# Kernel optimization log

Hardware: AMD Instinct MI355X
Metric: run time of the kernel (lower is better)

The kernel has to match this reference:

```python
"""Hybrid decoder block with parallel head groups (Hymba-style integration).

Per layer (pre-RMSNorm everywhere, plain residual adds):
  x = x + 1/2 * SwiGLU_1(RMSNorm(x))                      # macaron half-step FFN
  h = RMSNorm(x); p = h @ W_in                            # one combined input projection
     p -> [u_A | v_A | z_B]
     A: chunked causal gMLP spatial gating  u * (W_s v + b), 8 heads, chunks of 128
     B: multi-scale causal pooling mixer, 4 channel groups, windows 2/4/8/16
  x = x + concat(A, B) @ W_out                            # one output projection
  x = x + 1/2 * SwiGLU_2(RMSNorm(x))                      # macaron half-step FFN
Final RMSNorm.

Inputs: x (BATCH, SEQ, D_MODEL) float32, per-layer params stacked on a leading DEPTH axis.
Output: (BATCH, SEQ, D_MODEL).
"""
import jax, jax.numpy as jnp
from jax import lax

D_MODEL = 1024
BATCH = 8
SEQ = 4096
DEPTH = 1

D_FF = 2816
D_MIX = D_MODEL
A_WIDTH = D_MIX // 2
A_HEADS = 8
A_HEAD_DIM = A_WIDTH // A_HEADS
CHUNK = 128
B_WIDTH = D_MIX - A_WIDTH
POOL_WINDOWS = (2, 4, 8, 16)
B_GROUPS = len(POOL_WINDOWS)
B_GROUP_DIM = B_WIDTH // B_GROUPS
IN_COLS = 2 * A_WIDTH + B_WIDTH
EPS = 1e-6


def rmsnorm(x, g):
    xf = x.astype(jnp.float32)
    r = lax.rsqrt(jnp.mean(xf * xf, axis=-1, keepdims=True) + EPS)
    return (xf * r).astype(x.dtype) * g


def swiglu(h, w_gate, w_up, w_down):
    return (jax.nn.silu(h @ w_gate) * (h @ w_up)) @ w_down


def gmlp_mixer(u, v, v_gain, w_s, b_s):
    bsz, seq, _ = u.shape
    u = jax.nn.gelu(u)
    v = jax.nn.gelu(v).reshape(bsz, seq, A_HEADS, A_HEAD_DIM)
    v = rmsnorm(v, v_gain.reshape(A_HEADS, A_HEAD_DIM))
    v = v.reshape(bsz, seq // CHUNK, CHUNK, A_HEADS, A_HEAD_DIM)
    causal = jnp.tril(jnp.ones((CHUNK, CHUNK), dtype=bool))
    w = jnp.where(causal[None], w_s, jnp.zeros_like(w_s))
    v = jnp.einsum('hts,bnshd->bnthd', w, v) + b_s.T[None, None, :, :, None]
    return u * v.reshape(bsz, seq, A_WIDTH)


def pool_mixer(z, w_pool, scale):
    bsz, seq, _ = z.shape
    zf = z.astype(jnp.float32)
    cs = jnp.concatenate([jnp.zeros((bsz, 1, B_WIDTH), jnp.float32),
                          jnp.cumsum(zf, axis=1)], axis=1)
    pos = jnp.arange(1, seq + 1, dtype=jnp.int32)
    outs = []
    for g, win in enumerate(POOL_WINDOWS):
        sl = slice(g * B_GROUP_DIM, (g + 1) * B_GROUP_DIM)
        c = cs[..., sl]
        upper = c[:, 1:]
        lower = jnp.concatenate([jnp.zeros((bsz, win - 1, B_GROUP_DIM), jnp.float32),
                                 c[:, :seq - win + 1]], axis=1)
        count = jnp.minimum(pos, win).astype(jnp.float32)[None, :, None]
        d = ((upper - lower) / count - zf[..., sl]).astype(z.dtype)
        outs.append(d @ w_pool[g])
    return jnp.concatenate(outs, axis=-1) * scale


def setup_inputs(seed: int = 0) -> dict:
    key = jax.random.key(seed)
    ks = jax.random.split(key, 20)
    f32 = jnp.float32
    L = DEPTH

    def nrm(k, shape, s):
        return jax.random.normal(k, shape, f32) * s

    def gain(k, shape):
        return 1.0 + 0.05 * jax.random.normal(k, shape, f32)

    return {
        "x": jax.random.normal(ks[0], (BATCH, SEQ, D_MODEL), f32),
        "ffn1_norm": gain(ks[1], (L, D_MODEL)),
        "ffn1_w_gate": nrm(ks[2], (L, D_MODEL, D_FF), D_MODEL ** -0.5),
        "ffn1_w_up": nrm(ks[3], (L, D_MODEL, D_FF), D_MODEL ** -0.5),
        "ffn1_w_down": nrm(ks[4], (L, D_FF, D_MODEL), D_FF ** -0.5),
        "mix_norm": gain(ks[5], (L, D_MODEL)),
        "w_in": nrm(ks[6], (L, D_MODEL, IN_COLS), D_MODEL ** -0.5),
        "gmlp_v_norm": gain(ks[7], (L, A_WIDTH)),
        "gmlp_w_s": nrm(ks[8], (L, A_HEADS, CHUNK, CHUNK), 0.5 * CHUNK ** -0.5),
        "gmlp_b_s": 1.0 + 0.1 * jax.random.normal(ks[9], (L, A_HEADS, CHUNK), f32),
        "pool_w": nrm(ks[10], (L, B_GROUPS, B_GROUP_DIM, B_GROUP_DIM), B_GROUP_DIM ** -0.5),
        "pool_scale": gain(ks[11], (L, B_WIDTH)),
        "w_out": nrm(ks[12], (L, D_MIX, D_MODEL), D_MIX ** -0.5),
        "ffn2_norm": gain(ks[13], (L, D_MODEL)),
        "ffn2_w_gate": nrm(ks[14], (L, D_MODEL, D_FF), D_MODEL ** -0.5),
        "ffn2_w_up": nrm(ks[15], (L, D_MODEL, D_FF), D_MODEL ** -0.5),
        "ffn2_w_down": nrm(ks[16], (L, D_FF, D_MODEL), D_FF ** -0.5),
        "final_norm": gain(ks[17], (D_MODEL,)),
    }


def reference(x, ffn1_norm, ffn1_w_gate, ffn1_w_up, ffn1_w_down, mix_norm, w_in,
              gmlp_v_norm, gmlp_w_s, gmlp_b_s, pool_w, pool_scale, w_out,
              ffn2_norm, ffn2_w_gate, ffn2_w_up, ffn2_w_down, final_norm):
    for l in range(DEPTH):
        x = x + 0.5 * swiglu(rmsnorm(x, ffn1_norm[l]), ffn1_w_gate[l], ffn1_w_up[l], ffn1_w_down[l])
        p = rmsnorm(x, mix_norm[l]) @ w_in[l]
        u_a = p[..., :A_WIDTH]
        v_a = p[..., A_WIDTH:2 * A_WIDTH]
        z_b = p[..., 2 * A_WIDTH:]
        y_a = gmlp_mixer(u_a, v_a, gmlp_v_norm[l], gmlp_w_s[l], gmlp_b_s[l])
        y_b = pool_mixer(z_b, pool_w[l], pool_scale[l])
        x = x + jnp.concatenate([y_a, y_b], axis=-1) @ w_out[l]
        x = x + 0.5 * swiglu(rmsnorm(x, ffn2_norm[l]), ffn2_w_gate[l], ffn2_w_up[l], ffn2_w_down[l])
    return rmsnorm(x, final_norm)
```

## Files before the change

### kernel.hip

```cpp
#include <hip/hip_runtime.h>
#include <hip/hip_cooperative_groups.h>
#include <cstdio>
#include <cstdint>
namespace cg = cooperative_groups;
#ifndef PHM
#define PHM 0x1ff
#endif
#ifndef PROBE_REP
#define PROBE_REP -1
#endif
#ifndef MK_LAUNCHES
#define MK_LAUNCHES 1
#endif
namespace pg8 {
#define PG8_LAS __attribute__((address_space(3)))
typedef unsigned short bf16_t;
typedef short bf16x8 __attribute__((ext_vector_type(8)));
typedef float f32x4 __attribute__((ext_vector_type(4)));
typedef unsigned u32x4 __attribute__((ext_vector_type(4)));
constexpr int BM = 256, BK = 64, HALF = 128, HTB = HALF * BK * 2  , STAGE_BYTES = 8 * HTB, NXCD = 8, WGM = 8;

__host__ __device__ __forceinline__ int lds_byte(int r, int c) { const int st = (r >> 4) * 2 + (c >> 5), rr = r & 15, cc = c & 31, ob = rr * 64 + cc * 2; return st * 1024 + (ob ^ (((ob >> 9) & 1) << 5)); }
__host__ __device__ __forceinline__ void stage_rc(int b, int& R, int& C) { const int st = b / 1024, sb = b % 1024, swz = sb ^ (((sb >> 9) & 1) << 5); R = (st >> 1) * 16 + swz / 64; C = (st & 1) * 32 + (swz % 64) / 2; }
__host__ __device__ __forceinline__ int perm32(int rho) { const int n = rho >> 4, i = rho & 15; return 8 * (i >> 2) + 4 * n + (i & 3); }

struct Unit { int pm, pn; };
struct Gemm { const bf16_t* A; const bf16_t* Bt; int M, N, K; };

struct StaticOrder {
    int nM, nN, nwg, G, c;
    __host__ __device__ void init(int M, int N, int G_, int c_) { nM = M / BM; nN = N / BM; nwg = nM * nN; G = G_; c = c_; }
    __host__ __device__ bool next(int i, Unit& u) const {
        const long L = (long)i * G + c; if (L >= nwg) return false;
        int wgid = (int)L; { const int q = nwg / NXCD, r = nwg % NXCD, xcd = wgid % NXCD, off = wgid / NXCD; wgid = (xcd < r ? xcd * (q + 1) : r * (q + 1) + (xcd - r) * q) + off; }
        const int nig = WGM * nN, gid = wgid / nig, fm = gid * WGM, gsz = (nM - fm) < WGM ? (nM - fm) : WGM;
        u.pm = fm + ((wgid % nig) % gsz); u.pn = (wgid % nig) / gsz; return true;
    }
    __device__ __forceinline__ void a_ready(const Unit&) const {}
    __device__ __forceinline__ void done(const Unit&) const {}
};
__device__ __forceinline__ unsigned cvt_pk_bf16(float lo, float hi) { unsigned r; asm volatile("v_cvt_pk_bf16_f32 %0, %1, %2" : "=v"(r) : "v"(lo), "v"(hi)); return r; }
template <class Epi, class Sched, bool ALIGN_EPI = false, bool SP2 = false>
__device__ __forceinline__ void gemm_phase(PG8_LAS unsigned char* lds, const Gemm g, const Sched& S, const Epi& E, const int tid) {
    const int wid = __builtin_amdgcn_readfirstlane(tid >> 6), lane = tid & 63, wr = wid >> 2, wc = wid & 3, fr = lane & 15, fq = lane >> 4;
    const int K = g.K, nt = K / BK;
    unsigned voffA[2], voffB[2];
#pragma unroll
    for (int i = 0; i < 2; ++i) { int R, C; stage_rc(tid * 16 + i * 8192, R, C); const int Rb = Epi::PERM ? ((R & ~31) + perm32(R & 31)) : R;
        voffA[i] = (unsigned)(R * K + C) * 2u; voffB[i] = (unsigned)(Rb * K + C) * 2u; }
    const size_t kstep = (size_t)(BK * 2);
    const size_t hstep = (size_t)HALF * K * 2;
    const size_t tstep = 2 * hstep;
    const unsigned ldsw = (unsigned)wid * 1024u;
    const int aoff = lds_byte(wr * 64 + fr, fq * 8), boff = lds_byte(wc * 32 + fr, fq * 8);
#define PG8_SA(b, h) (((b) * 2 + (h)) * HTB)
#define PG8_SB(b, h) ((4 + (b) * 2 + (h)) * HTB)
#define PG8_STAGE(bufoff, gbase, voff) do { _Pragma("unroll") for (int _i = 0; _i < 2; ++_i) \
        __builtin_amdgcn_global_load_lds((const unsigned*)((const char*)(gbase) + (voff)[_i]), (PG8_LAS unsigned*)(lds + (bufoff) + ldsw + _i * 8192), 16, 0, 0); } while (0)
#define PG8_LDA(dst, b, h) do { _Pragma("unroll") for (int m = 0; m < 4; ++m) _Pragma("unroll") for (int k = 0; k < 2; ++k) dst[m][k] = *(const PG8_LAS bf16x8*)(lds + PG8_SA(b, h) + aoff + m * 2048 + k * 1024); } while (0)
#define PG8_LDB(dst, b, h) do { _Pragma("unroll") for (int n = 0; n < 2; ++n) _Pragma("unroll") for (int k = 0; k < 2; ++k) dst[n][k] = *(const PG8_LAS bf16x8*)(lds + PG8_SB(b, h) + boff + n * 2048 + k * 1024); } while (0)
#define PG8_MMA(ai, bj, At, Bt) do { __builtin_amdgcn_s_setprio(1); _Pragma("unroll") for (int m = 0; m < 4; ++m) _Pragma("unroll") for (int n = 0; n < 2; ++n) _Pragma("unroll") for (int k = 0; k < 2; ++k) \
        acc[ai][bj][m][n] = __builtin_amdgcn_mfma_f32_16x16x32_bf16(Bt[n][k], At[m][k], acc[ai][bj][m][n], 0, 0, 0); __builtin_amdgcn_s_setprio(0); } while (0)
#define PG8_WAIT_V(n) asm volatile("s_waitcnt vmcnt(" #n ")" ::: "memory")
#define PG8_WAIT_L(n) asm volatile("s_waitcnt lgkmcnt(" #n ")" ::: "memory")
#define PG8_BAR __builtin_amdgcn_s_barrier()
#define PG8_SCHED __builtin_amdgcn_sched_barrier(0)
    Unit cur, nxt; int ui = 0;
    if (!S.next(0, cur)) return;
    f32x4 acc[2][2][4][2];
#pragma unroll
    for (int a = 0; a < 2; ++a)
#pragma unroll
        for (int b = 0; b < 2; ++b)
#pragma unroll
            for (int m = 0; m < 4; ++m)
#pragma unroll
                for (int n = 0; n < 2; ++n) acc[a][b][m][n] = (f32x4){0.f, 0.f, 0.f, 0.f};
    bf16x8 At[4][2], B0[2][2], B1[2][2];
    const char* cA = (const char*)g.A + (size_t)cur.pm * tstep; const char* cB = (const char*)g.Bt + (size_t)cur.pn * tstep;
    S.a_ready(cur);
    if constexpr (SP2) {
        PG8_STAGE(PG8_SB(0, 0), cB, voffB); PG8_STAGE(PG8_SB(0, 1), cB + hstep, voffB); PG8_STAGE(PG8_SA(0, 0), cA, voffA); PG8_STAGE(PG8_SA(0, 1), cA + hstep, voffA);
        if (wr == 1) PG8_BAR;
        PG8_WAIT_V(2); PG8_BAR;
        PG8_STAGE(PG8_SB(1, 0), cB + kstep, voffB); PG8_STAGE(PG8_SA(1, 0), cA + kstep, voffA); PG8_STAGE(PG8_SB(1, 1), cB + hstep + kstep, voffB);
        PG8_WAIT_V(6); PG8_BAR;
    } else {
        PG8_STAGE(PG8_SB(0, 0), cB, voffB); PG8_STAGE(PG8_SA(0, 0), cA, voffA); PG8_STAGE(PG8_SB(0, 1), cB + hstep, voffB); PG8_STAGE(PG8_SA(0, 1), cA + hstep, voffA);
        if (wr == 1) PG8_BAR;
        PG8_WAIT_V(4); PG8_BAR;
        PG8_STAGE(PG8_SB(1, 0), cB + kstep, voffB); PG8_STAGE(PG8_SA(1, 0), cA + kstep, voffA); PG8_STAGE(PG8_SB(1, 1), cB + hstep + kstep, voffB);
        PG8_WAIT_V(6); PG8_BAR;
    }
    for (;;) {
        const bool has_next = S.next(ui + 1, nxt);
        const char* nA = has_next ? (const char*)g.A + (size_t)nxt.pm * tstep : cA; const char* nB = has_next ? (const char*)g.Bt + (size_t)nxt.pn * tstep : cB;
        for (int t = 0; t < nt; t += 2) {
            const bool last = (t == nt - 2);
            const char* a1 = cA + (size_t)(t + 1) * kstep;
            const char* a2 = last ? nA : cA + (size_t)(t + 2) * kstep; const char* b2 = last ? nB : cB + (size_t)(t + 2) * kstep;
            const char* a3 = a2 + kstep; const char* b3 = b2 + kstep;
            if (last && has_next) S.a_ready(nxt);
            if constexpr (SP2) {
            PG8_LDB(B0, 0, 0); PG8_LDB(B1, 0, 1); PG8_SCHED; PG8_LDA(At, 0, 0); PG8_STAGE(PG8_SA(1, 1), a1 + hstep, voffA);
            PG8_WAIT_V(8); PG8_WAIT_L(0); PG8_BAR; PG8_MMA(0, 0, At, B0); PG8_MMA(0, 1, At, B1); PG8_BAR; PG8_SCHED;
            PG8_LDA(At, 0, 1); PG8_STAGE(PG8_SB(0, 0), b2, voffB); PG8_STAGE(PG8_SB(0, 1), b2 + hstep, voffB); PG8_STAGE(PG8_SA(0, 0), a2, voffA);
            PG8_WAIT_V(8); PG8_WAIT_L(0); PG8_BAR; PG8_MMA(1, 0, At, B0); PG8_MMA(1, 1, At, B1); PG8_BAR; PG8_SCHED;
            PG8_LDB(B0, 1, 0); PG8_LDB(B1, 1, 1); PG8_SCHED; PG8_LDA(At, 1, 0); PG8_STAGE(PG8_SA(0, 1), a2 + hstep, voffA);
            PG8_WAIT_V(8); PG8_WAIT_L(0); PG8_BAR; PG8_MMA(0, 0, At, B0); PG8_MMA(0, 1, At, B1); PG8_BAR; PG8_SCHED;
            PG8_LDA(At, 1, 1); PG8_STAGE(PG8_SB(1, 0), b3, voffB); PG8_STAGE(PG8_SB(1, 1), b3 + hstep, voffB); PG8_STAGE(PG8_SA(1, 0), a3, voffA);
            PG8_WAIT_V(8); PG8_WAIT_L(0); PG8_BAR; PG8_MMA(1, 0, At, B0); PG8_MMA(1, 1, At, B1); PG8_BAR; PG8_SCHED;
            } else {
            PG8_LDB(B0, 0, 0); PG8_SCHED; PG8_LDA(At, 0, 0); PG8_STAGE(PG8_SA(1, 1), a1 + hstep, voffA);
            PG8_WAIT_L(8); PG8_BAR; PG8_WAIT_L(0); PG8_MMA(0, 0, At, B0); PG8_BAR; PG8_SCHED;
            PG8_LDB(B1, 0, 1); PG8_STAGE(PG8_SB(0, 0), b2, voffB);
            PG8_BAR; PG8_WAIT_L(0); PG8_MMA(0, 1, At, B1); PG8_BAR;
            PG8_LDA(At, 0, 1); PG8_STAGE(PG8_SA(0, 0), a2, voffA);
            PG8_BAR; PG8_WAIT_L(0); PG8_MMA(1, 0, At, B0); PG8_BAR; PG8_SCHED;
            PG8_STAGE(PG8_SB(0, 1), b2 + hstep, voffB);
            PG8_WAIT_V(6); PG8_BAR; PG8_MMA(1, 1, At, B1); PG8_BAR;
            PG8_LDB(B0, 1, 0); PG8_SCHED; PG8_LDA(At, 1, 0); PG8_STAGE(PG8_SA(0, 1), a2 + hstep, voffA);
            PG8_WAIT_L(8); PG8_BAR; PG8_WAIT_L(0); PG8_MMA(0, 0, At, B0); PG8_BAR; PG8_SCHED;
            PG8_LDB(B1, 1, 1); PG8_STAGE(PG8_SB(1, 0), b3, voffB);
            PG8_BAR; PG8_WAIT_L(0); PG8_MMA(0, 1, At, B1); PG8_BAR;
            PG8_LDA(At, 1, 1); PG8_STAGE(PG8_SA(1, 0), a3, voffA);
            PG8_BAR; PG8_WAIT_L(0); PG8_MMA(1, 0, At, B0); PG8_BAR; PG8_SCHED;
            PG8_STAGE(PG8_SB(1, 1), b3 + hstep, voffB);
            PG8_WAIT_V(6); PG8_BAR; PG8_MMA(1, 1, At, B1); PG8_BAR;
            }
        }
        if constexpr (ALIGN_EPI) { if (wr == 0) PG8_BAR; }
        if constexpr (!Epi::AFTER_DRAIN) { E(acc, cur, wr, wc, fr, fq); S.done(cur); }
        if (!has_next) break;
#pragma unroll
        for (int a = 0; a < 2; ++a)
#pragma unroll
            for (int b = 0; b < 2; ++b)
#pragma unroll
                for (int m = 0; m < 4; ++m)
#pragma unroll
                    for (int n = 0; n < 2; ++n) acc[a][b][m][n] = (f32x4){0.f, 0.f, 0.f, 0.f};
        cur = nxt; cA = nA; cB = nB; ++ui;
        if constexpr (ALIGN_EPI) { if (wr == 1) PG8_BAR; }
    }
    PG8_WAIT_V(0);
    if constexpr (!ALIGN_EPI) { if (wr == 0) PG8_BAR; }
    PG8_BAR;
    if constexpr (Epi::AFTER_DRAIN) { E.fused(acc, cur, wr, wc, fr, fq, lds, wid, lane); S.done(cur); }
#undef PG8_SA
#undef PG8_SB
#undef PG8_STAGE
#undef PG8_LDA
#undef PG8_LDB
#undef PG8_MMA
#undef PG8_WAIT_V
#undef PG8_WAIT_L
#undef PG8_BAR
#undef PG8_SCHED
}
}

namespace mk {
using pg8::bf16_t; using pg8::f32x4; using pg8::u32x4; using pg8::bf16x8; using pg8::Unit;
#define LAS __attribute__((address_space(3)))
typedef unsigned u32x2 __attribute__((ext_vector_type(2)));
constexpr int M = 32768, D = 1024, FF = 2816, NIN = 1536, AW = 512, SEQ = 4096;
constexpr float EPS = 1e-6f;
constexpr int LDS_BYTES = 147456;
constexpr size_t MiB = 1u << 20;
constexpr size_t WS_W1A = 0 * MiB, WS_W1D = 11 * MiB, WS_W2A = 17 * MiB, WS_W2D = 28 * MiB, WS_WIN = 34 * MiB, WS_WOUT = 37 * MiB, WS_WM = 39 * MiB, WS_SS = 40 * MiB,
                 WS_CTL = 41 * MiB, CTL_BYTES = 16384, WS_XB = 42 * MiB, WS_ACT = 106 * MiB, WS_U = WS_ACT, WS_V = WS_ACT + 32 * MiB, WS_Z = WS_ACT + 64 * MiB, WS_Y = WS_ACT + 96 * MiB, WS_END = 282 * MiB;

__device__ __forceinline__ float silu_f(float g) { return g * __builtin_amdgcn_rcpf(1.0f + __builtin_amdgcn_exp2f(-1.4426950409f * g)); }
__device__ __forceinline__ float gelu_f(float v) { const float w = v + 0.044715f * v * v * v; return v * __builtin_amdgcn_rcpf(1.0f + __builtin_amdgcn_exp2f(-2.3022081981f * w)); }
__device__ __forceinline__ float bf_lo(unsigned w) { return __uint_as_float(w << 16); }
__device__ __forceinline__ float bf_hi(unsigned w) { return __uint_as_float(w & 0xffff0000u); }
__device__ __forceinline__ u32x4 pack8(const f32x4 a, const f32x4 b) { u32x4 w; w.x = pg8::cvt_pk_bf16(a[0], a[1]); w.y = pg8::cvt_pk_bf16(a[2], a[3]); w.z = pg8::cvt_pk_bf16(b[0], b[1]); w.w = pg8::cvt_pk_bf16(b[2], b[3]); return w; }
__device__ __forceinline__ float row_rstd(const float* ss, int row) { return __builtin_amdgcn_rsqf(ss[row] * (1.0f / 1024.0f) + EPS); }
constexpr size_t SS_STRIDE = 32768;

struct EpiSwiglu {
    static constexpr bool PERM = true, AFTER_DRAIN = false;
    bf16_t* O; const float* ss;
    __device__ __forceinline__ void operator()(const f32x4 (&acc)[2][2][4][2], const Unit& u, int wr, int wc, int fr, int fq) const {
        const int row0 = u.pm * 256 + wr * 64 + fr, col0 = u.pn * 128 + wc * 32 + 8 * fq;
        float r[2][4];
#pragma unroll
        for (int ai = 0; ai < 2; ++ai)
#pragma unroll
            for (int m = 0; m < 4; ++m) r[ai][m] = row_rstd(ss, row0 + ai * 128 + m * 16);
#pragma unroll
        for (int ai = 0; ai < 2; ++ai)
#pragma unroll
            for (int m = 0; m < 4; ++m) {
                const float rr = r[ai][m];
                f32x4 o0, o1;
#pragma unroll
                for (int e = 0; e < 4; ++e) { o0[e] = silu_f(acc[ai][0][m][0][e] * rr) * (acc[ai][1][m][0][e] * rr); o1[e] = silu_f(acc[ai][0][m][1][e] * rr) * (acc[ai][1][m][1][e] * rr); }
                *(u32x4*)(O + (size_t)(row0 + ai * 128 + m * 16) * FF + col0) = pack8(o0, o1);
            }
    }
};
struct EpiRes {
    static constexpr bool PERM = true, AFTER_DRAIN = false;
    const float* base; float* out; bf16_t* xb; float* ss; float alpha;
    __device__ __forceinline__ void operator()(const f32x4 (&acc)[2][2][4][2], const Unit& u, int wr, int wc, int fr, int fq) const {
        const unsigned off0 = (unsigned)(u.pm * 256 + wr * 64 + fr) * (unsigned)D + (unsigned)(u.pn * 256 + wc * 32 + 8 * fq);
        const unsigned sso = (unsigned)(u.pm * 256 + wr * 64 + fr);
#pragma unroll
        for (int ai = 0; ai < 2; ++ai)
#pragma unroll
            for (int m = 0; m < 4; ++m) {
                float sq = 0.f;
#pragma unroll
                for (int bj = 0; bj < 2; ++bj) {
                    const unsigned off = off0 + (unsigned)((ai * 128 + m * 16) * D + bj * 128);
                    const f32x4 b0 = *(const f32x4*)(base + off), b1 = *(const f32x4*)(base + off + 4);
                    const f32x4 v0 = b0 + acc[ai][bj][m][0] * alpha, v1 = b1 + acc[ai][bj][m][1] * alpha;
                    *(f32x4*)(out + off) = v0; *(f32x4*)(out + off + 4) = v1;
                    if (xb) *(u32x4*)(xb + off) = pack8(v0, v1);
                    sq += (v0[0] * v0[0] + v0[1] * v0[1]) + (v0[2] * v0[2] + v0[3] * v0[3]) + (v1[0] * v1[0] + v1[1] * v1[1]) + (v1[2] * v1[2] + v1[3] * v1[3]);
                }
                sq += __shfl_xor(sq, 16); sq += __shfl_xor(sq, 32);
                if (fq == 0) __hip_atomic_fetch_add(ss + sso + (unsigned)(ai * 128 + m * 16), sq, __ATOMIC_RELAXED, __HIP_MEMORY_SCOPE_AGENT);
                asm volatile("" ::: "memory");
            }
    }
};
struct EpiWin {
    static constexpr bool PERM = true, AFTER_DRAIN = false;
    bf16_t *U, *V, *Z; const float* ss;
    __device__ __forceinline__ void operator()(const f32x4 (&acc)[2][2][4][2], const Unit& u, int wr, int wc, int fr, int fq) const {
        const int row0 = u.pm * 256 + wr * 64 + fr;
        float r[2][4];
#pragma unroll
        for (int ai = 0; ai < 2; ++ai)
#pragma unroll
            for (int m = 0; m < 4; ++m) r[ai][m] = row_rstd(ss, row0 + ai * 128 + m * 16);
        if (u.pn < 2) {
            const int col0 = u.pn * 256 + wc * 32 + 8 * fq;
#pragma unroll
            for (int ai = 0; ai < 2; ++ai)
#pragma unroll
                for (int m = 0; m < 4; ++m) { const float rr = r[ai][m]; bf16_t* rowp = U + (size_t)(row0 + ai * 128 + m * 16) * AW + col0;
#pragma unroll
                    for (int bj = 0; bj < 2; ++bj) { f32x4 o0, o1;
#pragma unroll
                        for (int e = 0; e < 4; ++e) { o0[e] = gelu_f(acc[ai][bj][m][0][e] * rr); o1[e] = gelu_f(acc[ai][bj][m][1][e] * rr); }
                        *(u32x4*)(rowp + bj * 128) = pack8(o0, o1); } }
        } else if (u.pn < 4) {
            const int colb = 64 * ((u.pn - 2) * 4 + wc) + 8 * fq;
#pragma unroll
            for (int ai = 0; ai < 2; ++ai)
#pragma unroll
                for (int m = 0; m < 4; ++m) { const float rr = r[ai][m]; f32x4 g[2][2]; float sq = 0.f;
#pragma unroll
                    for (int bj = 0; bj < 2; ++bj)
#pragma unroll
                        for (int n = 0; n < 2; ++n)
#pragma unroll
                            for (int e = 0; e < 4; ++e) { const float t = gelu_f(acc[ai][bj][m][n][e] * rr); g[bj][n][e] = t; sq += t * t; }
                    sq += __shfl_xor(sq, 16); sq += __shfl_xor(sq, 32);
                    const float hr = __builtin_amdgcn_rsqf(sq * (1.0f / 64.0f) + EPS);
                    bf16_t* rowp = V + (size_t)(row0 + ai * 128 + m * 16) * AW + colb;
#pragma unroll
                    for (int bj = 0; bj < 2; ++bj) *(u32x4*)(rowp + 32 * bj) = pack8(g[bj][0] * hr, g[bj][1] * hr); }
        } else {
            const int col0 = (u.pn - 4) * 256 + wc * 32 + 8 * fq;
#pragma unroll
            for (int ai = 0; ai < 2; ++ai)
#pragma unroll
                for (int m = 0; m < 4; ++m) { const float rr = r[ai][m]; bf16_t* rowp = Z + (size_t)(row0 + ai * 128 + m * 16) * AW + col0;
#pragma unroll
                    for (int bj = 0; bj < 2; ++bj) *(u32x4*)(rowp + bj * 128) = pack8(acc[ai][bj][m][0] * rr, acc[ai][bj][m][1] * rr); }
        }
    }
};

__device__ __forceinline__ float wave_sum(float v) {
#pragma unroll
    for (int o = 1; o < 64; o <<= 1) v += __shfl_xor(v, o);
    return v;
}
__device__ __forceinline__ void p0_transpose_item(const float* src, int ld, int Kd, int k0, int scol0, bf16_t* dst, int drow0, const float* gk, LAS float* scr, int lane) {
    float tv[32];
#pragma unroll
    for (int i = 0; i < 32; ++i) { const int kk = 2 * i + (lane >> 5); tv[i] = src[(size_t)(k0 + kk) * ld + scol0 + (lane & 31)]; }
    if (gk) {
#pragma unroll
        for (int i = 0; i < 32; ++i) tv[i] *= gk[k0 + 2 * i + (lane >> 5)];
    }
#pragma unroll
    for (int i = 0; i < 32; ++i) scr[(2 * i + (lane >> 5)) * 33 + (lane & 31)] = tv[i];
    asm volatile("s_waitcnt lgkmcnt(0)" ::: "memory");
    const int c = lane & 7;
#pragma unroll
    for (int j = 0; j < 4; ++j) { const int n = (lane >> 3) + 8 * j; const LAS float* s = scr + (8 * c) * 33 + n;
        u32x4 o; o.x = pg8::cvt_pk_bf16(s[0 * 33], s[1 * 33]); o.y = pg8::cvt_pk_bf16(s[2 * 33], s[3 * 33]); o.z = pg8::cvt_pk_bf16(s[4 * 33], s[5 * 33]); o.w = pg8::cvt_pk_bf16(s[6 * 33], s[7 * 33]);
        *(u32x4*)(dst + (size_t)(drow0 + n) * Kd + k0 + 8 * c) = o; }
    asm volatile("s_waitcnt lgkmcnt(0)" ::: "memory");
}

struct Params { const float* in[18]; float* out; unsigned char* ws; int ph_lo, ph_hi; };

__device__ __forceinline__ void p0_prep(const Params& p, LAS unsigned char* lds, int tid, int wave, int lane) {
    unsigned char* ws = p.ws;
    LAS float* scr = (LAS float*)(lds + wave * 16384);
    const int gw = blockIdx.x * 8 + wave, NGW = gridDim.x * 8;
    constexpr int I_A = 16 * 176, I_D = 44 * 32, I_IN = 16 * 32, I_OUT = 16 * 32, I_ZP = 1024;
    constexpr int NITEMS = I_ZP + 2 * (I_A + I_D) + I_IN + I_OUT;
    for (int it = gw; it < NITEMS; it += NGW) {
        int r = it;
        if (r < I_ZP) {
            const int g = r >> 8, kb = (r >> 4) & 15, jb = r & 15, k = 64 * kb + lane;
            const float* __restrict__ wrow = p.in[6] + (size_t)k * NIN + 1024 + 128 * g;
            const float* __restrict__ wp = p.in[10] + (size_t)g * 16384 + 8 * jb;
            float a[8];
#pragma unroll
            for (int j = 0; j < 8; ++j) a[j] = 0.f;
#pragma unroll
            for (int b = 0; b < 4; ++b) { f32x4 w4[8];
#pragma unroll
                for (int q = 0; q < 8; ++q) w4[q] = *(const f32x4*)(wrow + 32 * b + 4 * q);
#pragma unroll
                for (int q = 0; q < 8; ++q)
#pragma unroll
                    for (int e = 0; e < 4; ++e) { const float* wpi = wp + (size_t)(32 * b + 4 * q + e) * 128;
#pragma unroll
                        for (int j = 0; j < 8; ++j) a[j] += w4[q][e] * wpi[j]; } }
            const float gm = p.in[5][k];
            bf16_t* dst = (bf16_t*)(ws + WS_WIN) + (size_t)(1024 + 128 * g + 8 * jb) * D + k;
#pragma unroll
            for (int j = 0; j < 8; ++j) dst[(size_t)j * D] = (bf16_t)(pg8::cvt_pk_bf16(a[j] * gm, 0.f) & 0xffffu);
            continue;
        }
        r -= I_ZP;
        if (r < 2 * (I_A + I_D)) {
            const int l = r >= (I_A + I_D); if (l) r -= (I_A + I_D);
            const float* nrm = l ? p.in[13] : p.in[1]; const float* wg = l ? p.in[14] : p.in[2]; const float* wu = l ? p.in[15] : p.in[3]; const float* wd = l ? p.in[16] : p.in[4];
            bf16_t* dA = (bf16_t*)(ws + (l ? WS_W2A : WS_W1A)); bf16_t* dD = (bf16_t*)(ws + (l ? WS_W2D : WS_W1D));
            if (r < I_A) { const int kb = r / 176, rb = r % 176, pn = rb >> 3, bj = (rb >> 2) & 1, c0 = (rb & 3) * 32;
                p0_transpose_item(bj ? wu : wg, FF, D, 64 * kb, 128 * pn + c0, dA, 32 * rb, nrm, scr, lane); }
            else { r -= I_A; const int kb = r / 32, rb = r % 32; p0_transpose_item(wd, D, FF, 64 * kb, 32 * rb, dD, 32 * rb, nullptr, scr, lane); }
            continue;
        }
        r -= 2 * (I_A + I_D);
        if (r < I_IN) { const int kb = r / 32, rb = r % 32; int sc;
            if (rb < 16) sc = 32 * rb; else { const int q = rb - 16, pn = q >> 3, bj = (q >> 2) & 1, wc = q & 3; sc = 512 + 64 * (4 * pn + wc) + 32 * bj; }
            p0_transpose_item(p.in[6], NIN, D, 64 * kb, sc, (bf16_t*)(ws + WS_WIN), 32 * rb, p.in[5], scr, lane); continue; }
        r -= I_IN;
        { const int kb = r / 32, rb = r % 32; p0_transpose_item(p.in[12], D, D, 64 * kb, 32 * rb, (bf16_t*)(ws + WS_WOUT), 32 * rb, nullptr, scr, lane); }
    }
    for (int e8 = blockIdx.x * 512 + tid; e8 < 8 * 128 * 128 / 8; e8 += gridDim.x * 512) {
        const int e = e8 * 8, t = (e >> 7) & 127, s0 = e & 127;
        const f32x4 a = *(const f32x4*)(p.in[8] + e), b = *(const f32x4*)(p.in[8] + e + 4); f32x4 ma, mb;
#pragma unroll
        for (int j = 0; j < 4; ++j) { ma[j] = (s0 + j <= t) ? a[j] : 0.f; mb[j] = (s0 + 4 + j <= t) ? b[j] : 0.f; }
        *(u32x4*)((bf16_t*)(ws + WS_WM) + e) = pack8(ma, mb);
    }
    bf16_t* XB = (bf16_t*)(ws + WS_XB); float* ss = (float*)(ws + WS_SS);
    for (int i = blockIdx.x * 512 + tid; i < 3 * M / 4; i += gridDim.x * 512) ((f32x4*)(ss + SS_STRIDE))[i] = (f32x4){0.f, 0.f, 0.f, 0.f};
    for (int m = gw; m < M; m += 4 * NGW) {
        f32x4 v[4][4];
#pragma unroll
        for (int q = 0; q < 4; ++q) { const int mq = (m + q * NGW < M) ? m + q * NGW : m; const f32x4* xr = (const f32x4*)(p.in[0] + (size_t)mq * D) + lane;
#pragma unroll
            for (int j = 0; j < 4; ++j) v[q][j] = __builtin_nontemporal_load(xr + 64 * j); }
#pragma unroll
        for (int q = 0; q < 4; ++q) { const int mq = m + q * NGW; if (mq < M) {
            float sq = 0.f;
#pragma unroll
            for (int j = 0; j < 4; ++j) sq += (v[q][j][0] * v[q][j][0] + v[q][j][1] * v[q][j][1]) + (v[q][j][2] * v[q][j][2] + v[q][j][3] * v[q][j][3]);
            sq = wave_sum(sq);
            u32x2* o = (u32x2*)(XB + (size_t)mq * D) + lane;
#pragma unroll
            for (int j = 0; j < 4; ++j) { u32x2 w; w.x = pg8::cvt_pk_bf16(v[q][j][0], v[q][j][1]); w.y = pg8::cvt_pk_bf16(v[q][j][2], v[q][j][3]); o[64 * j] = w; }
            if (lane == 0) ss[mq] = sq; } }
    }
}

__device__ __forceinline__ f32x4 unpack4(const u32x2 z) { return (f32x4){bf_lo(z.x), bf_hi(z.x), bf_lo(z.y), bf_hi(z.y)}; }
template <int WIN> __device__ __forceinline__ void pool_task(const bf16_t* __restrict__ zc, bf16_t* __restrict__ yc, const size_t Rt, const int pos0, const f32x4 sc) {
    constexpr int H = WIN - 1;
    u32x2 raw[H + 8];
#pragma unroll
    for (int i = 0; i < H + 8; ++i) { const bool ok = pos0 - H + i >= 0; raw[i] = *(const u32x2*)(zc + (ok ? Rt - H + i : Rt) * AW); if (!ok) raw[i] = (u32x2){0u, 0u}; }
    f32x4 s = (f32x4){0.f, 0.f, 0.f, 0.f};
#pragma unroll
    for (int i = 0; i < H; ++i) s += unpack4(raw[i]);
#pragma unroll
    for (int t = 0; t < 8; ++t) {
        const f32x4 zt = unpack4(raw[H + t]); s += zt;
        const int pos = pos0 + t, cnt = (pos + 1 < WIN) ? pos + 1 : WIN; const float inv = 1.0f / (float)cnt;
        const f32x4 o = (s * inv - zt) * sc;
        u32x2 w; w.x = pg8::cvt_pk_bf16(o[0], o[1]); w.y = pg8::cvt_pk_bf16(o[2], o[3]);
        *(u32x2*)(yc + (Rt + t) * D) = w;
        s -= unpack4(raw[t]);
    }
}
__device__ __forceinline__ void p4_mixer(const Params& p, LAS unsigned char* lds, int tid, int wave, int lane) {
    unsigned char* ws = p.ws;
    const bf16_t* __restrict__ U = (const bf16_t*)(ws + WS_U); const bf16_t* __restrict__ V = (const bf16_t*)(ws + WS_V); const bf16_t* __restrict__ Z = (const bf16_t*)(ws + WS_Z); bf16_t* __restrict__ Y = (bf16_t*)(ws + WS_Y);
    const bf16_t* __restrict__ Wm = (const bf16_t*)(ws + WS_WM); const float* __restrict__ bs = p.in[9]; const float* __restrict__ pscale = p.in[11]; const float* __restrict__ vgain = p.in[7];
    constexpr int P = 136;
    LAS bf16_t* Vt = (LAS bf16_t*)lds;
    const int fr = lane & 15, fq = lane >> 4;
    for (int chunk = blockIdx.x; chunk < M / 128; chunk += gridDim.x) {
        const size_t R0 = (size_t)chunk * 128;
        {
            const int s = tid & 127, cq0 = tid >> 7; const bf16_t* vrow = V + (R0 + s) * AW + 8 * cq0; u32x4 v[16];
#pragma unroll
            for (int it = 0; it < 16; ++it) v[it] = *(const u32x4*)(vrow + 32 * it);
#pragma unroll
            for (int it = 0; it < 16; ++it) { LAS bf16_t* d = Vt + (8 * (cq0 + 4 * it)) * P + s;
                d[0 * P] = (bf16_t)(v[it].x & 0xffffu); d[1 * P] = (bf16_t)(v[it].x >> 16); d[2 * P] = (bf16_t)(v[it].y & 0xffffu); d[3 * P] = (bf16_t)(v[it].y >> 16);
                d[4 * P] = (bf16_t)(v[it].z & 0xffffu); d[5 * P] = (bf16_t)(v[it].z >> 16); d[6 * P] = (bf16_t)(v[it].w & 0xffffu); d[7 * P] = (bf16_t)(v[it].w >> 16); }
        }
        __syncthreads();
#pragma unroll 2
        for (int i = 0; i < 8; ++i) {
            const int h = i, ts = (wave + i) & 7, t = 16 * ts + fr;
            const size_t row = R0 + t;
            const bf16_t* wrow = Wm + (size_t)(h * 128 + t) * 128 + 8 * fq;
            bf16x8 wf[4];
#pragma unroll
            for (int ks = 0; ks < 4; ++ks) wf[ks] = *(const bf16x8*)(wrow + 32 * ks);
            const float bias = bs[h * 128 + t];
            u32x2 uu[4]; f32x4 gn[4];
#pragma unroll
            for (int nb = 0; nb < 4; ++nb) { const int col = 64 * h + 16 * nb + 4 * fq; uu[nb] = *(const u32x2*)(U + row * AW + col); gn[nb] = *(const f32x4*)(vgain + col); }
            f32x4 acc[4];
#pragma unroll
            for (int nb = 0; nb < 4; ++nb) acc[nb] = (f32x4){0.f, 0.f, 0.f, 0.f};
            const int nks = (ts >> 1) + 1;
#pragma unroll
            for (int ks = 0; ks < 4; ++ks) if (ks < nks) {
#pragma unroll
                for (int nb = 0; nb < 4; ++nb) { const bf16x8 vf = *(const LAS bf16x8*)(Vt + (64 * h + 16 * nb + fr) * P + 32 * ks + 8 * fq);
                    acc[nb] = __builtin_amdgcn_mfma_f32_16x16x32_bf16(vf, wf[ks], acc[nb], 0, 0, 0); }
            }
#pragma unroll
            for (int nb = 0; nb < 4; ++nb) { const int col = 64 * h + 16 * nb + 4 * fq;
                u32x2 w; w.x = pg8::cvt_pk_bf16(bf_lo(uu[nb].x) * (acc[nb][0] * gn[nb][0] + bias), bf_hi(uu[nb].x) * (acc[nb][1] * gn[nb][1] + bias));
                w.y = pg8::cvt_pk_bf16(bf_lo(uu[nb].y) * (acc[nb][2] * gn[nb][2] + bias), bf_hi(uu[nb].y) * (acc[nb][3] * gn[nb][3] + bias));
                *(u32x2*)(Y + row * D + col) = w; }
        }
        {
            const int g = wave & 3, cq = 32 * g + (lane & 31), q4 = (wave >> 2) * 2 + (lane >> 5);
            const bf16_t* zc = Z + 4 * cq; bf16_t* yc = Y + 512 + 4 * cq; const f32x4 sc = *(const f32x4*)(pscale + 4 * cq);
            const int pb = (chunk & 31) * 128 + 32 * q4; const size_t Rb = R0 + 32 * q4;
#pragma unroll 1
            for (int k = 0; k < 4; ++k) {
                if (g == 0) pool_task<2>(zc, yc, Rb + 8 * k, pb + 8 * k, sc);
                else if (g == 1) pool_task<4>(zc, yc, Rb + 8 * k, pb + 8 * k, sc);
                else if (g == 2) pool_task<8>(zc, yc, Rb + 8 * k, pb + 8 * k, sc);
                else pool_task<16>(zc, yc, Rb + 8 * k, pb + 8 * k, sc);
            }
        }
        __syncthreads();
    }
}

__device__ __forceinline__ void p8_final(const Params& p, int wave, int lane) {
    const float* ss = (const float*)(p.ws + WS_SS) + 3 * SS_STRIDE; const float* g = p.in[17];
    const int gw = blockIdx.x * 8 + wave, NGW = gridDim.x * 8;
    f32x4 gv[4];
#pragma unroll
    for (int j = 0; j < 4; ++j) gv[j] = ((const f32x4*)g)[lane + 64 * j];
    for (int m = gw; m < M; m += 4 * NGW) {
        f32x4 v[4][4]; float sv[4];
#pragma unroll
        for (int q = 0; q < 4; ++q) { const int mq = (m + q * NGW < M) ? m + q * NGW : m; const f32x4* xr = (const f32x4*)(p.out + (size_t)mq * D) + lane;
#pragma unroll
            for (int j = 0; j < 4; ++j) v[q][j] = xr[64 * j];
            sv[q] = ss[mq]; }
#pragma unroll
        for (int q = 0; q < 4; ++q) { const int mq = m + q * NGW; if (mq < M) {
            const float s0 = sv[q];
            const float r0 = __builtin_amdgcn_rsqf(s0 * (1.0f / 1024.0f) + EPS);
            f32x4* xo = (f32x4*)(p.out + (size_t)mq * D) + lane;
#pragma unroll
            for (int j = 0; j < 4; ++j) __builtin_nontemporal_store(v[q][j] * r0 * gv[j], xo + 64 * j); } }
    }
}

#define XB_TMO      128
#define XB_XCNT(j)  (256  + 64 * (j))
#define XB_XSUB(j)  (1280 + 64 * (j))
#define XB_XGEN(j)  (2304 + 64 * (j))
#define XB_TOP      3328
#define XB_TOPGEN   3392
#define XCD_BAR_WORDS 3456
#define XB_SPIN_CAP (1u << 18)

__device__ __forceinline__ unsigned xb_ld(unsigned* p)              { return __hip_atomic_load(p, __ATOMIC_RELAXED, __HIP_MEMORY_SCOPE_AGENT); }
__device__ __forceinline__ unsigned xb_add(unsigned* p, unsigned v) { return __hip_atomic_fetch_add(p, v, __ATOMIC_RELAXED, __HIP_MEMORY_SCOPE_AGENT); }
__device__ __forceinline__ unsigned xb_xcc_id() { return (unsigned)__builtin_amdgcn_s_getreg((3 << 11) | 20) & 0xFu; }
#define XB_SPIN(cond, bar) do { unsigned _sp = 0; while (cond) { __builtin_amdgcn_s_sleep(1); \
    if ((++_sp & 255u) == 0u) { if (xb_ld(&(bar)[XB_TMO])) break; if (_sp > XB_SPIN_CAP) { atomicAdd(&(bar)[XB_TMO], 1u); break; } } } } while (0)

struct XcdBarrier {
    unsigned* bar; unsigned x;
    volatile __attribute__((address_space(3))) unsigned* st;
};

__device__ __forceinline__ XcdBarrier xcd_barrier_post(unsigned* bar, volatile __attribute__((address_space(3))) unsigned* st) {
    XcdBarrier b; b.bar = bar; b.x = xb_xcc_id(); b.st = st;
    if (threadIdx.x == 0) (void)xb_add(&bar[XB_XCNT(b.x)], 1u);
    return b;
}
__device__ __forceinline__ void xcd_barrier_complete(unsigned* bar, unsigned x, unsigned& nloc, unsigned& nx) {
    const unsigned G = gridDim.x * gridDim.y * gridDim.z;
    unsigned sum, cnt, mine, sp = 0u;
    for (;;) {
        sum = 0u; cnt = 0u; mine = 0u;
#pragma unroll
        for (unsigned j = 0; j < 16; ++j) { const unsigned c = xb_ld(&bar[XB_XCNT(j)]); sum += c; cnt += (c > 0u) ? 1u : 0u; mine = (j == x) ? c : mine; }
        if (sum == G) break;
        __builtin_amdgcn_s_sleep(1);
        if ((++sp & 255u) == 0u) { if (xb_ld(&bar[XB_TMO])) break; if (sp > XB_SPIN_CAP) { atomicAdd(&bar[XB_TMO], 1u); break; } }
    }
    nloc = mine > 0u ? mine : 1u; nx = cnt > 0u ? cnt : 1u;
}

__device__ __forceinline__ void xcd_barrier(const XcdBarrier& b) {
    asm volatile("s_waitcnt vmcnt(0)" ::: "memory");
    __syncthreads();
    if (threadIdx.x == 0) {
        unsigned* bar = b.bar;
        __builtin_amdgcn_s_waitcnt(0);
        unsigned nloc = b.st[0], nx = b.st[1];
        if (nloc == 0u) { xcd_barrier_complete(bar, b.x, nloc, nx); b.st[0] = nloc; b.st[1] = nx; }
        const unsigned old = xb_add(&bar[XB_XSUB(b.x)], 1u);
        const unsigned gen = old / nloc;
        if (old + 1u == (gen + 1u) * nloc) {
            __builtin_amdgcn_fence(__ATOMIC_RELEASE, "agent");
            asm volatile("s_waitcnt vmcnt(0)" ::: "memory");
            const unsigned og = xb_add(&bar[XB_TOP], 1u);
            const unsigned tg = og / nx;
            if (og + 1u == (tg + 1u) * nx) xb_add(&bar[XB_TOPGEN], 1u);
            else XB_SPIN(xb_ld(&bar[XB_TOPGEN]) == tg, bar);
            __builtin_amdgcn_fence(__ATOMIC_ACQUIRE, "agent");
            xb_add(&bar[XB_XGEN(b.x)], 1u);
            asm volatile("s_waitcnt vmcnt(0)" ::: "memory");
        } else {
            XB_SPIN(xb_ld(&bar[XB_XGEN(b.x)]) == gen, bar);
            __builtin_amdgcn_fence(__ATOMIC_ACQUIRE, "agent");
            asm volatile("s_waitcnt vmcnt(0)" ::: "memory");
        }
    }
    __syncthreads();
}

template <int PH> __device__ __forceinline__ void run_phase(const Params& p, LAS unsigned char* lds, const int wave0) {
    int tid = wave0 * 64 + (int)__builtin_amdgcn_mbcnt_hi(~0u, __builtin_amdgcn_mbcnt_lo(~0u, 0u)); asm volatile("" : "+v"(tid));
    const int lane = tid & 63, wave = __builtin_amdgcn_readfirstlane(tid >> 6);
    unsigned char* ws = p.ws;
    bf16_t* XB = (bf16_t*)(ws + WS_XB); bf16_t* ACT = (bf16_t*)(ws + WS_ACT); float* ss = (float*)(ws + WS_SS);
    const int G = gridDim.x, c = blockIdx.x;
    if constexpr (PH == 0) p0_prep(p, lds, tid, wave, lane);
    if constexpr (PH == 1 || PH == 6) {
        pg8::Gemm g{XB, (const bf16_t*)(ws + (PH == 1 ? WS_W1A : WS_W2A)), M, 2 * FF, D}; pg8::StaticOrder S; S.init(M, 2 * FF, G, c);
        EpiSwiglu E{ACT, ss + (PH == 1 ? 0 : 2) * SS_STRIDE};
        pg8::gemm_phase<EpiSwiglu, pg8::StaticOrder, true, true>(lds, g, S, E, tid);
    }
    if constexpr (PH == 2 || PH == 7) {
        pg8::Gemm g{ACT, (const bf16_t*)(ws + (PH == 2 ? WS_W1D : WS_W2D)), M, D, FF}; pg8::StaticOrder S; S.init(M, D, G, c);
        EpiRes E{PH == 2 ? p.in[0] : p.out, p.out, PH == 2 ? XB : nullptr, ss + (PH == 2 ? 1 : 3) * SS_STRIDE, 0.5f};
        pg8::gemm_phase<EpiRes, pg8::StaticOrder, true, true>(lds, g, S, E, tid);
    }
    if constexpr (PH == 3) {
        pg8::Gemm g{XB, (const bf16_t*)(ws + WS_WIN), M, NIN, D}; pg8::StaticOrder S; S.init(M, NIN, G, c);
        EpiWin E{(bf16_t*)(ws + WS_U), (bf16_t*)(ws + WS_V), (bf16_t*)(ws + WS_Z), ss + SS_STRIDE};
        pg8::gemm_phase<EpiWin, pg8::StaticOrder, true, true>(lds, g, S, E, tid);
    }
    if constexpr (PH == 4) p4_mixer(p, lds, tid, wave, lane);
    if constexpr (PH == 5) {
        pg8::Gemm g{(const bf16_t*)(ws + WS_Y), (const bf16_t*)(ws + WS_WOUT), M, D, D}; pg8::StaticOrder S; S.init(M, D, G, c);
        EpiRes E{p.out, p.out, XB, ss + 2 * SS_STRIDE, 1.0f};
        pg8::gemm_phase<EpiRes, pg8::StaticOrder, true, true>(lds, g, S, E, tid);
    }
    if constexpr (PH == 8) p8_final(p, wave, lane);
}
__global__ void __launch_bounds__(512, 2) fwd(Params p) {
    extern __shared__ __attribute__((aligned(16))) unsigned char lds_raw[];
    LAS unsigned char* lds = (LAS unsigned char*)lds_raw;
    const int wave0 = __builtin_amdgcn_readfirstlane(threadIdx.x >> 6);
    const int lo = p.ph_lo, hi = p.ph_hi;
    volatile LAS unsigned* st = (volatile LAS unsigned*)(lds + LDS_BYTES - 64);
    if (threadIdx.x < 2) st[threadIdx.x] = 0u;
    __syncthreads();
    XcdBarrier bar; bar.bar = (unsigned*)(p.ws + WS_CTL); bar.x = 0; bar.st = st;
    const bool use_cg = hi > 9;
    if (hi - lo > 1 && !use_cg) bar = xcd_barrier_post((unsigned*)(p.ws + WS_CTL), st);
#define MK_SEAM() do { if (use_cg) cg::this_grid().sync(); else xcd_barrier(bar); } while (0)
#define MK_PHASE(k) if (lo <= (k) && (k) < hi) { if ((PHM >> (k)) & 1) run_phase<k>(p, lds, wave0); if (PROBE_REP == (k)) { MK_SEAM(); run_phase<k>(p, lds, wave0); } if ((k) + 1 < hi) MK_SEAM(); }
    MK_PHASE(0) MK_PHASE(1) MK_PHASE(2) MK_PHASE(3) MK_PHASE(4) MK_PHASE(5) MK_PHASE(6) MK_PHASE(7) MK_PHASE(8)
#undef MK_SEAM
#undef MK_PHASE
}
}

extern "C" void kernel_launch(void* const* d_in, const int* in_sizes, int n_in, void* d_out, int out_size, void* d_ws, size_t ws_size, hipStream_t stream) {
    static int grid = 0;
    if (grid == 0) {
        if (n_in != 18 || out_size != mk::M * mk::D || ws_size < mk::WS_END) { fprintf(stderr, "kernel_launch: unexpected shapes (n_in %d out %d ws %zu)\n", n_in, out_size, ws_size); grid = -1; return; }
        int dev = 0, cus = 0;
        if (hipGetDevice(&dev) != hipSuccess || hipDeviceGetAttribute(&cus, hipDeviceAttributeMultiprocessorCount, dev) != hipSuccess) { grid = -1; return; }
        if (hipFuncSetAttribute((const void*)mk::fwd, hipFuncAttributeMaxDynamicSharedMemorySize, mk::LDS_BYTES) != hipSuccess) { fprintf(stderr, "kernel_launch: hipFuncSetAttribute failed\n"); grid = -1; return; }
        grid = cus;
    }
    if (grid < 0) return;
    mk::Params p{};
    for (int i = 0; i < 18; ++i) p.in[i] = (const float*)d_in[i];
    p.out = (float*)d_out; p.ws = (unsigned char*)d_ws;
#if MK_LAUNCHES == 1
    if (hipMemsetAsync((char*)d_ws + mk::WS_CTL, 0, mk::CTL_BYTES, stream) != hipSuccess) { fprintf(stderr, "kernel_launch: memset of the barrier words failed\n"); return; }
    p.ph_lo = 0; p.ph_hi = 9;
    void* args[] = {&p};
    hipError_t e = hipLaunchCooperativeKernel((const void*)mk::fwd, dim3(grid), dim3(512), args, mk::LDS_BYTES, stream);
    if (e != hipSuccess) fprintf(stderr, "cooperative launch failed: %s (grid %d)\n", hipGetErrorString(e), grid);
#else
    for (int ph = 0; ph < 9; ++ph) { p.ph_lo = ph; p.ph_hi = ph + 1; hipLaunchKernelGGL(mk::fwd, dim3(grid), dim3(512), mk::LDS_BYTES, stream, p); }
#endif
}
```

Measured before the change: 1.377 ms.

## Fuse final RMSNorm into FFN2 down-proj epilogue via per-row-block counters

```diff
diff --git a/kernel.hip b/kernel.hip
--- a/kernel.hip
+++ b/kernel.hip
@@ -169,7 +169,7 @@
 constexpr int LDS_BYTES = 147456;
 constexpr size_t MiB = 1u << 20;
 constexpr size_t WS_W1A = 0 * MiB, WS_W1D = 11 * MiB, WS_W2A = 17 * MiB, WS_W2D = 28 * MiB, WS_WIN = 34 * MiB, WS_WOUT = 37 * MiB, WS_WM = 39 * MiB, WS_SS = 40 * MiB,
-                 WS_CTL = 41 * MiB, CTL_BYTES = 16384, WS_XB = 42 * MiB, WS_ACT = 106 * MiB, WS_U = WS_ACT, WS_V = WS_ACT + 32 * MiB, WS_Z = WS_ACT + 64 * MiB, WS_Y = WS_ACT + 96 * MiB, WS_END = 282 * MiB;
+                 WS_CTL = 41 * MiB, CTL_BYTES = 65536,  WS_XB = 42 * MiB, WS_ACT = 106 * MiB, WS_U = WS_ACT, WS_V = WS_ACT + 32 * MiB, WS_Z = WS_ACT + 64 * MiB, WS_Y = WS_ACT + 96 * MiB, WS_END = 282 * MiB;
 
 __device__ __forceinline__ float silu_f(float g) { return g * __builtin_amdgcn_rcpf(1.0f + __builtin_amdgcn_exp2f(-1.4426950409f * g)); }
 __device__ __forceinline__ float gelu_f(float v) { const float w = v + 0.044715f * v * v * v; return v * __builtin_amdgcn_rcpf(1.0f + __builtin_amdgcn_exp2f(-2.3022081981f * w)); }
@@ -178,6 +178,7 @@
 __device__ __forceinline__ u32x4 pack8(const f32x4 a, const f32x4 b) { u32x4 w; w.x = pg8::cvt_pk_bf16(a[0], a[1]); w.y = pg8::cvt_pk_bf16(a[2], a[3]); w.z = pg8::cvt_pk_bf16(b[0], b[1]); w.w = pg8::cvt_pk_bf16(b[2], b[3]); return w; }
 __device__ __forceinline__ float row_rstd(const float* ss, int row) { return __builtin_amdgcn_rsqf(ss[row] * (1.0f / 1024.0f) + EPS); }
 constexpr size_t SS_STRIDE = 32768;
+constexpr int CNT_WORD0 = 4096;
 
 struct EpiSwiglu {
     static constexpr bool PERM = true, AFTER_DRAIN = false;
@@ -201,9 +202,9 @@
             }
     }
 };
-struct EpiRes {
+template <bool BASE_F32> struct EpiRes {
     static constexpr bool PERM = true, AFTER_DRAIN = false;
-    const float* base; float* out; bf16_t* xb; float* ss; float alpha;
+    const float* basef; bf16_t* xb; float* ss; float alpha;
     __device__ __forceinline__ void operator()(const f32x4 (&acc)[2][2][4][2], const Unit& u, int wr, int wc, int fr, int fq) const {
         const unsigned off0 = (unsigned)(u.pm * 256 + wr * 64 + fr) * (unsigned)D + (unsigned)(u.pn * 256 + wc * 32 + 8 * fq);
         const unsigned sso = (unsigned)(u.pm * 256 + wr * 64 + fr);
@@ -215,16 +216,65 @@
 #pragma unroll
                 for (int bj = 0; bj < 2; ++bj) {
                     const unsigned off = off0 + (unsigned)((ai * 128 + m * 16) * D + bj * 128);
-                    const f32x4 b0 = *(const f32x4*)(base + off), b1 = *(const f32x4*)(base + off + 4);
+                    f32x4 b0, b1;
+                    if constexpr (BASE_F32) { b0 = *(const f32x4*)(basef + off); b1 = *(const f32x4*)(basef + off + 4); }
+                    else { const u32x4 w = *(const u32x4*)(xb + off); b0 = (f32x4){bf_lo(w.x), bf_hi(w.x), bf_lo(w.y), bf_hi(w.y)}; b1 = (f32x4){bf_lo(w.z), bf_hi(w.z), bf_lo(w.w), bf_hi(w.w)}; }
                     const f32x4 v0 = b0 + acc[ai][bj][m][0] * alpha, v1 = b1 + acc[ai][bj][m][1] * alpha;
-                    *(f32x4*)(out + off) = v0; *(f32x4*)(out + off + 4) = v1;
-                    if (xb) *(u32x4*)(xb + off) = pack8(v0, v1);
+                    *(u32x4*)(xb + off) = pack8(v0, v1);
+                    sq += (v0[0] * v0[0] + v0[1] * v0[1]) + (v0[2] * v0[2] + v0[3] * v0[3]) + (v1[0] * v1[0] + v1[1] * v1[1]) + (v1[2] * v1[2] + v1[3] * v1[3]);
+                }
+                sq += __shfl_xor(sq, 16); sq += __shfl_xor(sq, 32);
+                if (fq == 0) __hip_atomic_fetch_add(ss + sso + (unsigned)(ai * 128 + m * 16), sq, __ATOMIC_RELAXED, __HIP_MEMORY_SCOPE_AGENT);
+                if (m & 1) asm volatile("" ::: "memory");
+            }
+    }
+};
+struct EpiResFinal {
+    static constexpr bool PERM = true, AFTER_DRAIN = false;
+    const bf16_t* xb; float* out; float* ss; unsigned* cnt; const float* gfin; float alpha;
+    __device__ __forceinline__ void operator()(f32x4 (&acc)[2][2][4][2], const Unit& u, int wr, int wc, int fr, int fq) const {
+        const unsigned off0 = (unsigned)(u.pm * 256 + wr * 64 + fr) * (unsigned)D + (unsigned)(u.pn * 256 + wc * 32 + 8 * fq);
+        const unsigned sso = (unsigned)(u.pm * 256 + wr * 64 + fr);
+#pragma unroll
+        for (int ai = 0; ai < 2; ++ai)
+#pragma unroll
+            for (int m = 0; m < 4; ++m) {
+                float sq = 0.f;
+#pragma unroll
+                for (int bj = 0; bj < 2; ++bj) {
+                    const unsigned off = off0 + (unsigned)((ai * 128 + m * 16) * D + bj * 128);
+                    const u32x4 w = *(const u32x4*)(xb + off);
+                    const f32x4 b0 = (f32x4){bf_lo(w.x), bf_hi(w.x), bf_lo(w.y), bf_hi(w.y)}, b1 = (f32x4){bf_lo(w.z), bf_hi(w.z), bf_lo(w.w), bf_hi(w.w)};
+                    const f32x4 v0 = b0 + acc[ai][bj][m][0] * alpha, v1 = b1 + acc[ai][bj][m][1] * alpha;
+                    acc[ai][bj][m][0] = v0; acc[ai][bj][m][1] = v1;
                     sq += (v0[0] * v0[0] + v0[1] * v0[1]) + (v0[2] * v0[2] + v0[3] * v0[3]) + (v1[0] * v1[0] + v1[1] * v1[1]) + (v1[2] * v1[2] + v1[3] * v1[3]);
                 }
                 sq += __shfl_xor(sq, 16); sq += __shfl_xor(sq, 32);
                 if (fq == 0) __hip_atomic_fetch_add(ss + sso + (unsigned)(ai * 128 + m * 16), sq, __ATOMIC_RELAXED, __HIP_MEMORY_SCOPE_AGENT);
                 asm volatile("" ::: "memory");
             }
+        asm volatile("s_waitcnt vmcnt(0)" ::: "memory");
+        unsigned* c = cnt + 64 * u.pm;
+        if (fr == 0 && fq == 0) __hip_atomic_fetch_add(c, 1u, __ATOMIC_RELAXED, __HIP_MEMORY_SCOPE_AGENT);
+        unsigned spins = 0;
+        while ((unsigned)__builtin_amdgcn_readfirstlane(__hip_atomic_load(c, __ATOMIC_RELAXED, __HIP_MEMORY_SCOPE_AGENT)) < 32u) { __builtin_amdgcn_s_sleep(2); if (++spins > (1u << 20)) break; }
+        f32x4 gv[2][2];
+#pragma unroll
+        for (int bj = 0; bj < 2; ++bj)
+#pragma unroll
+            for (int n = 0; n < 2; ++n) gv[bj][n] = *(const f32x4*)(gfin + u.pn * 256 + bj * 128 + wc * 32 + 8 * fq + 4 * n);
+        float tot[2][4];
+#pragma unroll
+        for (int ai = 0; ai < 2; ++ai)
+#pragma unroll
+            for (int m = 0; m < 4; ++m) tot[ai][m] = __hip_atomic_load(ss + sso + (unsigned)(ai * 128 + m * 16), __ATOMIC_RELAXED, __HIP_MEMORY_SCOPE_AGENT);
+#pragma unroll
+        for (int ai = 0; ai < 2; ++ai)
+#pragma unroll
+            for (int m = 0; m < 4; ++m) { const float r = __builtin_amdgcn_rsqf(tot[ai][m] * (1.0f / 1024.0f) + EPS);
+#pragma unroll
+                for (int bj = 0; bj < 2; ++bj) { const unsigned off = off0 + (unsigned)((ai * 128 + m * 16) * D + bj * 128);
+                    __builtin_nontemporal_store(acc[ai][bj][m][0] * r * gv[bj][0], (f32x4*)(out + off)); __builtin_nontemporal_store(acc[ai][bj][m][1] * r * gv[bj][1], (f32x4*)(out + off + 4)); } }
     }
 };
 struct EpiWin {
@@ -458,29 +508,6 @@
             }
         }
         __syncthreads();
-    }
-}
-
-__device__ __forceinline__ void p8_final(const Params& p, int wave, int lane) {
-    const float* ss = (const float*)(p.ws + WS_SS) + 3 * SS_STRIDE; const float* g = p.in[17];
-    const int gw = blockIdx.x * 8 + wave, NGW = gridDim.x * 8;
-    f32x4 gv[4];
-#pragma unroll
-    for (int j = 0; j < 4; ++j) gv[j] = ((const f32x4*)g)[lane + 64 * j];
-    for (int m = gw; m < M; m += 4 * NGW) {
-        f32x4 v[4][4]; float sv[4];
-#pragma unroll
-        for (int q = 0; q < 4; ++q) { const int mq = (m + q * NGW < M) ? m + q * NGW : m; const f32x4* xr = (const f32x4*)(p.out + (size_t)mq * D) + lane;
-#pragma unroll
-            for (int j = 0; j < 4; ++j) v[q][j] = xr[64 * j];
-            sv[q] = ss[mq]; }
-#pragma unroll
-        for (int q = 0; q < 4; ++q) { const int mq = m + q * NGW; if (mq < M) {
-            const float s0 = sv[q];
-            const float r0 = __builtin_amdgcn_rsqf(s0 * (1.0f / 1024.0f) + EPS);
-            f32x4* xo = (f32x4*)(p.out + (size_t)mq * D) + lane;
-#pragma unroll
-            for (int j = 0; j < 4; ++j) __builtin_nontemporal_store(v[q][j] * r0 * gv[j], xo + 64 * j); } }
     }
 }
 
@@ -564,10 +591,15 @@
         EpiSwiglu E{ACT, ss + (PH == 1 ? 0 : 2) * SS_STRIDE};
         pg8::gemm_phase<EpiSwiglu, pg8::StaticOrder, true, true>(lds, g, S, E, tid);
     }
-    if constexpr (PH == 2 || PH == 7) {
-        pg8::Gemm g{ACT, (const bf16_t*)(ws + (PH == 2 ? WS_W1D : WS_W2D)), M, D, FF}; pg8::StaticOrder S; S.init(M, D, G, c);
-        EpiRes E{PH == 2 ? p.in[0] : p.out, p.out, PH == 2 ? XB : nullptr, ss + (PH == 2 ? 1 : 3) * SS_STRIDE, 0.5f};
-        pg8::gemm_phase<EpiRes, pg8::StaticOrder, true, true>(lds, g, S, E, tid);
+    if constexpr (PH == 2) {
+        pg8::Gemm g{ACT, (const bf16_t*)(ws + WS_W1D), M, D, FF}; pg8::StaticOrder S; S.init(M, D, G, c);
+        EpiRes<true> E{p.in[0], XB, ss + SS_STRIDE, 0.5f};
+        pg8::gemm_phase<EpiRes<true>, pg8::StaticOrder, true, true>(lds, g, S, E, tid);
+    }
+    if constexpr (PH == 7) {
+        pg8::Gemm g{ACT, (const bf16_t*)(ws + WS_W2D), M, D, FF}; pg8::StaticOrder S; S.init(M, D, G, c);
+        EpiResFinal E{XB, p.out, ss + 3 * SS_STRIDE, (unsigned*)(ws + WS_CTL) + CNT_WORD0, p.in[17], 0.5f};
+        pg8::gemm_phase<EpiResFinal, pg8::StaticOrder, true, true>(lds, g, S, E, tid);
     }
     if constexpr (PH == 3) {
         pg8::Gemm g{XB, (const bf16_t*)(ws + WS_WIN), M, NIN, D}; pg8::StaticOrder S; S.init(M, NIN, G, c);
@@ -577,10 +609,9 @@
     if constexpr (PH == 4) p4_mixer(p, lds, tid, wave, lane);
     if constexpr (PH == 5) {
         pg8::Gemm g{(const bf16_t*)(ws + WS_Y), (const bf16_t*)(ws + WS_WOUT), M, D, D}; pg8::StaticOrder S; S.init(M, D, G, c);
-        EpiRes E{p.out, p.out, XB, ss + 2 * SS_STRIDE, 1.0f};
-        pg8::gemm_phase<EpiRes, pg8::StaticOrder, true, true>(lds, g, S, E, tid);
-    }
-    if constexpr (PH == 8) p8_final(p, wave, lane);
+        EpiRes<false> E{nullptr, XB, ss + 2 * SS_STRIDE, 1.0f};
+        pg8::gemm_phase<EpiRes<false>, pg8::StaticOrder, true, true>(lds, g, S, E, tid);
+    }
 }
 __global__ void __launch_bounds__(512, 2) fwd(Params p) {
     extern __shared__ __attribute__((aligned(16))) unsigned char lds_raw[];
@@ -591,11 +622,11 @@
     if (threadIdx.x < 2) st[threadIdx.x] = 0u;
     __syncthreads();
     XcdBarrier bar; bar.bar = (unsigned*)(p.ws + WS_CTL); bar.x = 0; bar.st = st;
-    const bool use_cg = hi > 9;
+    const bool use_cg = hi > 8;
     if (hi - lo > 1 && !use_cg) bar = xcd_barrier_post((unsigned*)(p.ws + WS_CTL), st);
 #define MK_SEAM() do { if (use_cg) cg::this_grid().sync(); else xcd_barrier(bar); } while (0)
 #define MK_PHASE(k) if (lo <= (k) && (k) < hi) { if ((PHM >> (k)) & 1) run_phase<k>(p, lds, wave0); if (PROBE_REP == (k)) { MK_SEAM(); run_phase<k>(p, lds, wave0); } if ((k) + 1 < hi) MK_SEAM(); }
-    MK_PHASE(0) MK_PHASE(1) MK_PHASE(2) MK_PHASE(3) MK_PHASE(4) MK_PHASE(5) MK_PHASE(6) MK_PHASE(7) MK_PHASE(8)
+    MK_PHASE(0) MK_PHASE(1) MK_PHASE(2) MK_PHASE(3) MK_PHASE(4) MK_PHASE(5) MK_PHASE(6) MK_PHASE(7)
 #undef MK_SEAM
 #undef MK_PHASE
 }
@@ -614,13 +645,13 @@
     mk::Params p{};
     for (int i = 0; i < 18; ++i) p.in[i] = (const float*)d_in[i];
     p.out = (float*)d_out; p.ws = (unsigned char*)d_ws;
+    if (hipMemsetAsync((char*)d_ws + mk::WS_CTL, 0, mk::CTL_BYTES, stream) != hipSuccess) { fprintf(stderr, "kernel_launch: memset of the barrier words failed\n"); return; }
 #if MK_LAUNCHES == 1
-    if (hipMemsetAsync((char*)d_ws + mk::WS_CTL, 0, mk::CTL_BYTES, stream) != hipSuccess) { fprintf(stderr, "kernel_launch: memset of the barrier words failed\n"); return; }
-    p.ph_lo = 0; p.ph_hi = 9;
+    p.ph_lo = 0; p.ph_hi = 8;
     void* args[] = {&p};
     hipError_t e = hipLaunchCooperativeKernel((const void*)mk::fwd, dim3(grid), dim3(512), args, mk::LDS_BYTES, stream);
     if (e != hipSuccess) fprintf(stderr, "cooperative launch failed: %s (grid %d)\n", hipGetErrorString(e), grid);
 #else
-    for (int ph = 0; ph < 9; ++ph) { p.ph_lo = ph; p.ph_hi = ph + 1; hipLaunchKernelGGL(mk::fwd, dim3(grid), dim3(512), mk::LDS_BYTES, stream, p); }
+    for (int ph = 0; ph < 8; ++ph) { p.ph_lo = ph; p.ph_hi = ph + 1; hipLaunchKernelGGL(mk::fwd, dim3(grid), dim3(512), mk::LDS_BYTES, stream, p); }
 #endif
 }
```

Result: faster. 1.263 ms (-8.3%).
